# Optimization experiments

Hardware: AMD Instinct MI355X
Metric: run time of the kernel (lower is better)

## Reference

```python
"""Hybrid interleaved decoder trunk: DEPTH layers with alternating token mixers.

Layer i (i even): forgetting attention (FoX). Layer i (i odd): dilated sliding-window
attention with three (window, dilation) head groups merged by softmax denominators.
Every layer is a Conformer-style macaron: half-step SwiGLU -> token mixer -> half-step
SwiGLU. Each sub-layer has pre-RMSNorm plus adaLN shift/scale/gate from the conditioning c.

Inputs:  x (BATCH, SEQ, D_MODEL) f32, c (BATCH, D_MODEL) f32, positions (BATCH, SEQ) int32,
         plus per-layer parameters.
Output:  (BATCH, SEQ, D_MODEL).
"""
import jax, jax.numpy as jnp
from jax import lax

D_MODEL = 1024
BATCH = 8
SEQ = 4096
DEPTH = 4

N_MIXERS = 2
HEAD_DIM = 64
FOX_HEADS = D_MODEL // HEAD_DIM
DIL_HEADS = D_MODEL // HEAD_DIM
DIL_CONFIGS = ((128, 1), (512, 4), (2048, 16))
N_DIL_GROUPS = len(DIL_CONFIGS)
ROPE_THETA = 500000.0
ROPE_DIM = HEAD_DIM // 4
D_FF = 2816
Q_BLOCK = 128
EPS = 1e-6
MACARON_WEIGHT = 0.5
N_SUBLAYERS = 3
N_FOX_LAYERS = (DEPTH + 1) // 2
N_DIL_LAYERS = DEPTH // 2
FOX_IN = 3 * FOX_HEADS * HEAD_DIM + FOX_HEADS
DIL_IN = N_DIL_GROUPS * 3 * DIL_HEADS * HEAD_DIM


def rms_norm(x, g):
    xf = x.astype(jnp.float32)
    y = xf * lax.rsqrt(jnp.mean(xf * xf, axis=-1, keepdims=True) + EPS)
    return (y * g.astype(jnp.float32)).astype(x.dtype)


def modulate(h, shift, scale):
    return h * (1.0 + scale[:, None, :]) + shift[:, None, :]


def swiglu(h, w_gate, w_up, w_down):
    return (jax.nn.silu(h @ w_gate) * (h @ w_up)) @ w_down


def rope_tables(positions):
    half = ROPE_DIM // 2
    inv_freq = ROPE_THETA ** (-(jnp.arange(half, dtype=jnp.float32) * 2.0 / ROPE_DIM))
    ang = positions.astype(jnp.float32)[..., None] * inv_freq
    return jnp.cos(ang)[:, :, None, :], jnp.sin(ang)[:, :, None, :]


def apply_rope(x, cos, sin):
    half = ROPE_DIM // 2
    xr = x[..., :ROPE_DIM].astype(jnp.float32)
    x1, x2 = xr[..., :half], xr[..., half:]
    rot = jnp.concatenate([x1 * cos - x2 * sin, x2 * cos + x1 * sin], axis=-1).astype(x.dtype)
    return jnp.concatenate([rot, x[..., ROPE_DIM:]], axis=-1)


def fox_attention(h, w_in, b_f, q_gain, k_gain, w_out):
    """Forgetting attention: causal softmax with logit[t,s] += sum_{s<j<=t} log f_j, QK-norm, no rotary."""
    B, S, _ = h.shape
    H, hd = FOX_HEADS, HEAD_DIM
    proj = h @ w_in
    qkv = proj[..., : 3 * H * hd].reshape(B, S, 3, H, hd)
    f_logit = proj[..., 3 * H * hd:].astype(jnp.float32) + b_f.astype(jnp.float32)
    q = rms_norm(qkv[:, :, 0], q_gain).transpose(0, 2, 1, 3)
    k = rms_norm(qkv[:, :, 1], k_gain).transpose(0, 2, 1, 3)
    v = qkv[:, :, 2].transpose(0, 2, 1, 3)
    cum = jnp.cumsum(jax.nn.log_sigmoid(f_logit), axis=1).transpose(0, 2, 1)
    scale = hd ** -0.5
    outs = []
    for blk in range(S // Q_BLOCK):
        q0 = blk * Q_BLOCK
        kv_len = q0 + Q_BLOCK
        logits = jnp.einsum("bhqd,bhkd->bhqk", q[:, :, q0:kv_len], k[:, :, :kv_len]).astype(jnp.float32) * scale
        logits = logits + cum[:, :, q0:kv_len, None] - cum[:, :, None, :kv_len]
        q_idx = q0 + jnp.arange(Q_BLOCK)
        k_idx = jnp.arange(kv_len)
        mask = k_idx[None, :] <= q_idx[:, None]
        logits = jnp.where(mask[None, None], logits, -jnp.inf)
        p = jax.nn.softmax(logits, axis=-1).astype(v.dtype)
        outs.append(jnp.einsum("bhqk,bhkd->bhqd", p, v[:, :, :kv_len]))
    o = jnp.concatenate(outs, axis=2).transpose(0, 2, 1, 3).reshape(B, S, H * hd)
    return o @ w_out


def dilated_group(q, k, v, window, dilation):
    """Causal dilated window: query t attends t, t-d, t-2d, ..., t-window (keys gathered by stride).
    Returns output (B,S,H,hd) and log softmax denominator (B,S,H)."""
    B, S, H, hd = q.shape
    n_keys = window // dilation + 1
    offsets = dilation * jnp.arange(n_keys)
    scale = hd ** -0.5

    def block_fn(q0):
        qb = lax.dynamic_slice_in_dim(q, q0, Q_BLOCK, axis=1)
        t = q0 + jnp.arange(Q_BLOCK)
        idx = t[:, None] - offsets[None, :]
        valid = idx >= 0
        idx_c = jnp.maximum(idx, 0)
        kb = jnp.take(k, idx_c, axis=1)
        vb = jnp.take(v, idx_c, axis=1)
        logits = jnp.einsum("bqhd,bqkhd->bhqk", qb, kb).astype(jnp.float32) * scale
        logits = jnp.where(valid[None, None], logits, -jnp.inf)
        lse = jax.nn.logsumexp(logits, axis=-1)
        p = jnp.exp(logits - lse[..., None]).astype(v.dtype)
        ob = jnp.einsum("bhqk,bqkhd->bqhd", p, vb)
        return ob, lse

    starts = jnp.arange(S // Q_BLOCK) * Q_BLOCK
    o, lse = lax.map(block_fn, starts)
    o = o.transpose(1, 0, 2, 3, 4).reshape(B, S, H, hd)
    lse = lse.transpose(1, 0, 3, 2).reshape(B, S, H)
    return o, lse


def dilated_attention(h, cos, sin, w_in, q_gain, k_gain, w_out):
    """LongNet-style mixture of dilations; groups merged per head slot by softmax denominators."""
    B, S, _ = h.shape
    H, hd = DIL_HEADS, HEAD_DIM
    proj = (h @ w_in).reshape(B, S, N_DIL_GROUPS, 3, H, hd)
    outs, lses = [], []
    for g, (window, dilation) in enumerate(DIL_CONFIGS):
        q = apply_rope(rms_norm(proj[:, :, g, 0], q_gain[g]), cos, sin)
        k = apply_rope(rms_norm(proj[:, :, g, 1], k_gain[g]), cos, sin)
        o, lse = dilated_group(q, k, proj[:, :, g, 2], window, dilation)
        outs.append(o)
        lses.append(lse)
    alpha = jax.nn.softmax(jnp.stack(lses, axis=0), axis=0)
    o = jnp.sum(alpha[..., None] * jnp.stack(outs, axis=0).astype(jnp.float32), axis=0).astype(h.dtype)
    return o.reshape(B, S, H * hd) @ w_out


def setup_inputs(seed: int = 0) -> dict:
    key = jax.random.key(seed)
    ks = jax.random.split(key, 20)
    D = D_MODEL
    nrm = jax.random.normal
    x = nrm(ks[0], (BATCH, SEQ, D), jnp.float32)
    c = nrm(ks[1], (BATCH, D), jnp.float32)
    offs = jax.random.randint(ks[2], (BATCH, 1), 0, 4096, dtype=jnp.int32)
    positions = (offs + jnp.arange(SEQ, dtype=jnp.int32)[None, :]).astype(jnp.int32)
    mod_w = nrm(ks[3], (DEPTH, D, N_SUBLAYERS * 3 * D), jnp.float32) * (0.5 * D ** -0.5)
    mod_b = nrm(ks[4], (DEPTH, N_SUBLAYERS * 3 * D), jnp.float32) * 0.01
    norm_g = 1.0 + 0.02 * nrm(ks[5], (DEPTH, N_SUBLAYERS, D), jnp.float32)
    ffn_w_gate = nrm(ks[6], (DEPTH, 2, D, D_FF), jnp.float32) * D ** -0.5
    ffn_w_up = nrm(ks[7], (DEPTH, 2, D, D_FF), jnp.float32) * D ** -0.5
    ffn_w_down = nrm(ks[8], (DEPTH, 2, D_FF, D), jnp.float32) * D_FF ** -0.5
    fox_w_in = nrm(ks[9], (N_FOX_LAYERS, D, FOX_IN), jnp.float32) * D ** -0.5
    fox_b_f = jax.random.uniform(ks[10], (N_FOX_LAYERS, FOX_HEADS), jnp.float32, 1.0, 6.0)
    fox_q_g = 1.0 + 0.02 * nrm(ks[11], (N_FOX_LAYERS, HEAD_DIM), jnp.float32)
    fox_k_g = 1.0 + 0.02 * nrm(ks[12], (N_FOX_LAYERS, HEAD_DIM), jnp.float32)
    fox_w_out = nrm(ks[13], (N_FOX_LAYERS, FOX_HEADS * HEAD_DIM, D), jnp.float32) * (FOX_HEADS * HEAD_DIM) ** -0.5
    dil_w_in = nrm(ks[14], (N_DIL_LAYERS, D, DIL_IN), jnp.float32) * D ** -0.5
    dil_q_g = 1.0 + 0.02 * nrm(ks[15], (N_DIL_LAYERS, N_DIL_GROUPS, HEAD_DIM), jnp.float32)
    dil_k_g = 1.0 + 0.02 * nrm(ks[16], (N_DIL_LAYERS, N_DIL_GROUPS, HEAD_DIM), jnp.float32)
    dil_w_out = nrm(ks[17], (N_DIL_LAYERS, DIL_HEADS * HEAD_DIM, D), jnp.float32) * (DIL_HEADS * HEAD_DIM) ** -0.5
    return {"x": x, "c": c, "positions": positions, "mod_w": mod_w, "mod_b": mod_b,
            "norm_g": norm_g, "ffn_w_gate": ffn_w_gate, "ffn_w_up": ffn_w_up,
            "ffn_w_down": ffn_w_down, "fox_w_in": fox_w_in, "fox_b_f": fox_b_f,
            "fox_q_g": fox_q_g, "fox_k_g": fox_k_g, "fox_w_out": fox_w_out,
            "dil_w_in": dil_w_in, "dil_q_g": dil_q_g, "dil_k_g": dil_k_g, "dil_w_out": dil_w_out}


def reference(x, c, positions, mod_w, mod_b, norm_g, ffn_w_gate, ffn_w_up, ffn_w_down,
              fox_w_in, fox_b_f, fox_q_g, fox_k_g, fox_w_out,
              dil_w_in, dil_q_g, dil_k_g, dil_w_out):
    B = x.shape[0]
    D = x.shape[-1]
    cos, sin = rope_tables(positions)
    c_act = jax.nn.silu(c)
    for i in range(DEPTH):
        mod = (c_act @ mod_w[i] + mod_b[i]).reshape(B, N_SUBLAYERS, 3, D)
        shift, scale, gate = mod[:, :, 0], mod[:, :, 1], mod[:, :, 2]
        h = modulate(rms_norm(x, norm_g[i, 0]), shift[:, 0], scale[:, 0])
        x = x + MACARON_WEIGHT * gate[:, 0, None, :] * swiglu(h, ffn_w_gate[i, 0], ffn_w_up[i, 0], ffn_w_down[i, 0])
        h = modulate(rms_norm(x, norm_g[i, 1]), shift[:, 1], scale[:, 1])
        j = i // N_MIXERS
        if i % N_MIXERS == 0:
            y = fox_attention(h, fox_w_in[j], fox_b_f[j], fox_q_g[j], fox_k_g[j], fox_w_out[j])
        else:
            y = dilated_attention(h, cos, sin, dil_w_in[j], dil_q_g[j], dil_k_g[j], dil_w_out[j])
        x = x + gate[:, 1, None, :] * y
        h = modulate(rms_norm(x, norm_g[i, 2]), shift[:, 2], scale[:, 2])
        x = x + MACARON_WEIGHT * gate[:, 2, None, :] * swiglu(h, ffn_w_gate[i, 1], ffn_w_up[i, 1], ffn_w_down[i, 1])
    return x
```

## Files before the change

kernel.hip:

```cpp
#include <hip/hip_runtime.h>
#include <hip/hip_cooperative_groups.h>
#include <cstdio>
#include <cstdint>
#include <cmath>
namespace cg = cooperative_groups;
namespace pg8 {
#define PG8_LAS __attribute__((address_space(3)))
typedef unsigned short bf16_t;
typedef short bf16x8 __attribute__((ext_vector_type(8)));
typedef float f32x4 __attribute__((ext_vector_type(4)));
typedef unsigned u32x4 __attribute__((ext_vector_type(4)));
constexpr int BM = 256, BK = 64, HALF = 128, HTB = HALF * BK * 2  , STAGE_BYTES = 8 * HTB, NXCD = 8, WGM = 8;

__host__ __device__ __forceinline__ int lds_byte(int r, int c) { const int st = (r >> 4) * 2 + (c >> 5), rr = r & 15, cc = c & 31, ob = rr * 64 + cc * 2; return st * 1024 + (ob ^ (((ob >> 9) & 1) << 5)); }
__host__ __device__ __forceinline__ void stage_rc(int b, int& R, int& C) { const int st = b / 1024, sb = b % 1024, swz = sb ^ (((sb >> 9) & 1) << 5); R = (st >> 1) * 16 + swz / 64; C = (st & 1) * 32 + (swz % 64) / 2; }
__host__ __device__ __forceinline__ int perm32(int rho) { const int n = rho >> 4, i = rho & 15; return 8 * (i >> 2) + 4 * n + (i & 3); }

struct Unit { int pm, pn; };
struct Gemm { const bf16_t* A; const bf16_t* Bt; int M, N, K; };

struct StaticOrder {
    int nM, nN, nwg, G, c;
    __host__ __device__ void init(int M, int N, int G_, int c_) { nM = M / BM; nN = N / BM; nwg = nM * nN; G = G_; c = c_; }
    __host__ __device__ bool next(int i, Unit& u) const {
// ... 123 lines not shown
#pragma unroll
                    for (int bj = 0; bj < 2; ++bj) {
                        const f32x4 v0 = v[bj][0], v1 = v[bj][1];
                        u32x4 w; w.x = cvt_pk_bf16(v0[0], v0[1]); w.y = cvt_pk_bf16(v0[2], v0[3]); w.z = cvt_pk_bf16(v1[0], v1[1]); w.w = cvt_pk_bf16(v1[2], v1[3]);
                        *(u32x4*)(rowp + bj * 32) = w;
                    }
                }
        }
    }
};

struct EpiAny {
    static constexpr bool PERM = true, AFTER_DRAIN = false;
    int kind; EpiSwiGLU s; EpiResid r; EpiQKV q;
    __device__ __forceinline__ void operator()(const f32x4 (&acc)[2][2][4][2], const Unit& u, int wr, int wc, int fr, int fq) const {
        if (kind == 0) s(acc, u, wr, wc, fr, fq); else if (kind == 1) r(acc, u, wr, wc, fr, fq); else q(acc, u, wr, wc, fr, fq);
    }
};
template <class Epi, class Sched, bool ALIGN_EPI = false, bool SP2 = false>
__device__ __forceinline__ void gemm_phase(PG8_LAS unsigned char* lds, const Gemm g, const Sched& S, const Epi& E) {
    int tid_ = threadIdx.x; asm volatile("" : "+v"(tid_)); const int tid = tid_, wid = __builtin_amdgcn_readfirstlane(tid >> 6), lane = tid & 63, wr = wid >> 2, wc = wid & 3, fr = lane & 15, fq = lane >> 4;
    const int K = g.K, nt = K / BK;
    unsigned voffA[2], voffB[2];
#pragma unroll
    for (int i = 0; i < 2; ++i) { int R, C; stage_rc(tid * 16 + i * 8192, R, C); const int Rb = Epi::PERM ? ((R & ~31) + perm32(R & 31)) : R;
        voffA[i] = (unsigned)(R * K + C) * 2u; voffB[i] = (unsigned)(Rb * K + C) * 2u; }
    const size_t kstep = (size_t)(BK * 2);
    const size_t hstep = (size_t)HALF * K * 2;
    const size_t tstep = 2 * hstep;
    const unsigned ldsw = (unsigned)wid * 1024u;
    const int aoff = lds_byte(wr * 64 + fr, fq * 8), boff = lds_byte(wc * 32 + fr, fq * 8);
// ... 111 lines not shown
typedef short v4i16_t __attribute__((ext_vector_type(4)));
typedef float f32x4 __attribute__((ext_vector_type(4)));
typedef float f32x16 __attribute__((ext_vector_type(16)));
typedef unsigned u32x4 __attribute__((ext_vector_type(4)));
constexpr int KOFF = 0, VOFF = 16384, CUM_OFF = 32768, WSF_OFF = 49152, PF_OFF = 51200;
constexpr float LOG2E = 1.4426950408889634f;
__device__ __forceinline__ int crow(int r, int hi) { return (r & 3) + 8 * (r >> 2) + 4 * hi; }
__device__ __forceinline__ unsigned cvtpk(float lo, float hi) { unsigned r; asm volatile("v_cvt_pk_bf16_f32 %0, %1, %2" : "=v"(r) : "v"(lo), "v"(hi)); return r; }
__device__ __forceinline__ s16x4 vtr(const LAS unsigned char* p) { return __builtin_bit_cast(s16x4, __builtin_amdgcn_ds_read_tr16_b64_v4i16((LAS v4i16_t*)p)); }

struct Unit {
    const bf16_t* Q; const bf16_t* K; const bf16_t* V; bf16_t* O;
    long stride;
    int q0, t_lo, t_hi, window;
    int bias;
    float* lse; long lse_stride;
};

__device__ __forceinline__ void unit_run(LAS unsigned char* lds, const Unit& U) {
    int tid_ = threadIdx.x; asm volatile("" : "+v"(tid_)); const int tid = tid_, lane = tid & 63, r32 = lane & 31, hi = lane >> 5;
    const int wid = __builtin_amdgcn_readfirstlane(tid >> 6);
    const int srow = tid >> 3, sch = tid & 7;
    const bf16_t* kg = U.K + (long)srow * U.stride + sch * 8;
    const bf16_t* vg = U.V + (long)srow * U.stride + sch * 8;
    const int kst = KOFF + sch * 1024 + srow * 16;
    const int vst = VOFF + (sch >> 2) * 4096 + srow * 64 + (sch & 3) * 16;
    const int uq = U.q0 + wid * 32 + r32;
    bf16x8 qr[4];
#pragma unroll
    for (int d0 = 0; d0 < 4; ++d0) qr[d0] = *(const bf16x8*)(U.Q + (long)uq * U.stride + d0 * 16 + hi * 8);
// ... 73 lines not shown
            }
            const LAS unsigned char* vp = vp0 + cur * 8192;
#pragma unroll
            for (int ks = 0; ks < 4; ++ks) {
                const s16x4 a0 = vtr(vp + ks * 1024), a1 = vtr(vp + ks * 1024 + 512), c0 = vtr(vp + 4096 + ks * 1024), c1 = vtr(vp + 4096 + ks * 1024 + 512);
                const bf16x8 pa = __builtin_bit_cast(bf16x8, pw[ks]);
                const bf16x8 v0 = (bf16x8){a0[0], a0[1], a0[2], a0[3], a1[0], a1[1], a1[2], a1[3]};
                const bf16x8 v1 = (bf16x8){c0[0], c0[1], c0[2], c0[3], c1[0], c1[1], c1[2], c1[3]};
                o0 = __builtin_amdgcn_mfma_f32_32x32x16_bf16(pa, v0, o0, 0, 0, 0);
                o1 = __builtin_amdgcn_mfma_f32_32x32x16_bf16(pa, v1, o1, 0, 0, 0);
            }
        }
        if (more) { *(LAS u32x4*)(lds + kst + (cur ^ 1) * 8192) = kreg; *(LAS u32x4*)(lds + vst + (cur ^ 1) * 8192) = vreg; }
    }
    l += __shfl_xor(l, 32);
    if (hi == 0) { wsf[32 + r32] = l; if (U.lse) U.lse[(long)uq * U.lse_stride] = m + __builtin_amdgcn_logf(l); }
    bf16_t* Ow = U.O + (long)(U.q0 + wid * 32) * U.stride;
#pragma unroll
    for (int g = 0; g < 4; ++g) {
        const f32x4 lv = *(const LAS f32x4*)(wsf + 32 + 8 * g + 4 * hi);
#pragma unroll
        for (int e = 0; e < 4; ++e) {
            const int r = 4 * g + e; const float rl = 1.0f / lv[e];
            bf16_t* op = Ow + (long)crow(r, hi) * U.stride + r32;
            const unsigned w0 = cvtpk(o0[r] * rl, 0.f), w1 = cvtpk(o1[r] * rl, 0.f);
            op[0] = (bf16_t)(w0 & 0xffffu); op[32] = (bf16_t)(w1 & 0xffffu);
        }
    }
}
#undef LAS
}
#define LAS __attribute__((address_space(3)))
typedef unsigned short bf16_t;
typedef float f32x4 __attribute__((ext_vector_type(4)));
typedef unsigned u32x4 __attribute__((ext_vector_type(4)));
typedef unsigned u32x2 __attribute__((ext_vector_type(2)));

constexpr int NB = 8, SEQ = 4096, DM = 1024, MT = NB * SEQ, FF = 2816, NH = 16, MODN = 9216;
constexpr int NTHREADS = 512, NWAVES = 8;
constexpr float LOG2E = 1.4426950408889634f;
constexpr size_t MiB = (size_t)1 << 20;
constexpr size_t WS_BAR = 0, WS_BAR_BYTES = 16384;
constexpr size_t WS_MOD = 1 * MiB, WS_COS = 3 * MiB, WS_SIN = 4 * MiB, WS_CUM = 5 * MiB, WS_CHT = 7 * MiB, WS_LSE = 8 * MiB;
constexpr size_t WS_W = 16 * MiB, FFN_BLK = (size_t)(2 * FF * DM + DM * FF) * 2, FFN_DOWN_OFF = (size_t)2 * FF * DM * 2;
constexpr size_t WS_FOXIN = WS_W + 8 * FFN_BLK, FOXIN_SZ = (size_t)3072 * DM * 2;
// ... 224 lines not shown
#pragma unroll
        for (int g = 0; g < 3; ++g) {
            const u32x4* p = (const u32x4*)(qkv + (size_t)row * 9216 + g * 3072 + 16 * lane);
            const u32x4 v0 = p[0], v1 = p[1]; const float wg = w[g] * inv;
#pragma unroll
            for (int e = 0; e < 4; ++e) { acc[2 * e] += wg * bflo(v0[e]); acc[2 * e + 1] += wg * bfhi(v0[e]); acc[8 + 2 * e] += wg * bflo(v1[e]); acc[8 + 2 * e + 1] += wg * bfhi(v1[e]); }
        }
        u32x4 o0, o1;
#pragma unroll
        for (int e = 0; e < 4; ++e) { o0[e] = pk2(acc[2 * e], acc[2 * e + 1]); o1[e] = pk2(acc[8 + 2 * e], acc[8 + 2 * e + 1]); }
        u32x4* op = (u32x4*)(hout + (size_t)row * DM + 16 * lane);
        op[0] = o0; op[1] = o1;
    }
}

__device__ __forceinline__ void fox_attn_phase(LAS unsigned char* lds, bf16_t* Qb, const bf16_t* Kb, const bf16_t* Vb, const float* cumloc, const float* chtot) {
    const int tid = fresh_tid(), lane = tid & 63;
    const int G = gridDim.x;
    LAS float* cumL = (LAS float*)(lds + att::CUM_OFF);
    LAS float* pfL = (LAS float*)(lds + att::PF_OFF);
    LAS float* wtL = (LAS float*)(lds + att::PF_OFF + 1024);
    for (int i = 0;; ++i) {
        const int id = i * G + blockIdx.x; if (id >= NB * NH * 16) break;
        const int bh = id & 127, jj = id >> 7, qb = jj ^ ((jj >> 1) & 1);
        __syncthreads();
        {
            float v = (tid < 256) ? chtot[bh * 256 + tid] : 0.f; const float own = v;
#pragma unroll
            for (int off = 1; off < 64; off <<= 1) { const float t = __shfl_up(v, off); if (lane >= off) v += t; }
            if (lane == 63 && tid < 256) wtL[tid >> 6] = v;
            __syncthreads();
            float pre = 0.f;
            for (int w = 0; w < (tid >> 6); ++w) pre += (w < 4) ? wtL[w] : 0.f;
            if (tid < 256) pfL[tid] = v - own + pre;
        }
        __syncthreads();
        const int nk = qb * 256 + 256;
        for (int s = tid; s < nk; s += NTHREADS) cumL[s] = -(cumloc[(size_t)bh * SEQ + s] + pfL[s >> 4]) * LOG2E;
        att::Unit U;
        const size_t base = (size_t)(bh >> 4) * SEQ * DM + (size_t)(bh & 15) * 64;
        U.Q = Qb + base; U.K = Kb + base; U.V = Vb + base; U.O = Qb + base; U.stride = DM;
        U.q0 = qb * 256; U.t_lo = 0; U.t_hi = 4 * qb + 4; U.window = 1 << 30; U.bias = 1; U.lse = nullptr; U.lse_stride = 0;
        att::unit_run(lds, U);
    }
}
__device__ __forceinline__ void dil_attn_phase(LAS unsigned char* lds, bf16_t* qkv, float* lse) {
    const int G = gridDim.x;
    for (int i = 0;; ++i) {
        const int id = i * G + blockIdx.x; if (id >= 4 * NH * 48) break;
        const int sub = id & 15, g = (id >> 4) % 3, h = (id / 48) & 15, bl = id / 768;
        int d, rho, blk;
        if (g == 0) { d = 1; rho = 0; blk = sub; } else if (g == 1) { d = 4; rho = sub >> 2; blk = sub & 3; } else { d = 16; rho = sub; blk = 0; }
        __syncthreads();
        att::Unit U;
        const size_t rowl = (size_t)bl * SEQ + rho;
        bf16_t* qp = qkv + rowl * 9216 + (size_t)g * 3072 + h * 64;
        U.Q = qp; U.K = qp + 1024; U.V = qp + 2048; U.O = qp; U.stride = (long)d * 9216;
        U.q0 = blk * 256; U.t_lo = (4 * blk - 2 > 0) ? 4 * blk - 2 : 0; U.t_hi = 4 * blk + 4; U.window = 128; U.bias = 0;
        U.lse = lse + (rowl * 3 + g) * NH + h; U.lse_stride = (long)d * 48;
        att::unit_run(lds, U);
    }
}

#define XB_TMO      128
#define XB_XCNT(j)  (256  + 64 * (j))
#define XB_XSUB(j)  (1280 + 64 * (j))
#define XB_XGEN(j)  (2304 + 64 * (j))
#define XB_TOP      3328
#define XB_TOPGEN   3392
#define XCD_BAR_WORDS 3456
#define XB_SPIN_CAP (1u << 18)

__device__ __forceinline__ unsigned xb_ld(unsigned* p)              { return __hip_atomic_load(p, __ATOMIC_RELAXED, __HIP_MEMORY_SCOPE_AGENT); }
// ... 51 lines not shown
            __builtin_amdgcn_fence(__ATOMIC_ACQUIRE, "agent");
            asm volatile("s_waitcnt vmcnt(0)" ::: "memory");
        }
    }
    __syncthreads();
}

#ifndef PMASK
#define PMASK 255
#endif
enum { OP_NORM = 0, OP_GU = 1, OP_DOWN = 2, OP_QKV = 3, OP_ATT = 4, OP_OUT = 5, OP_PROJ = 6, OP_DATT = 7, OP_MERGE = 8 };
constexpr int N_PHASES = 1 + 2 * 10 + 2 * 14;

typedef const Args __attribute__((address_space(4))) CArgs;
__device__ __forceinline__ CArgs& fresh_args() { unsigned long long p = (unsigned long long)__builtin_amdgcn_kernarg_segment_ptr(); asm volatile("" : "+s"(p)); return *(CArgs*)p; }
__device__ __forceinline__ void run_phase(LAS unsigned char* lds, int ph) {
    CArgs& a = fresh_args();
    if (ph == 0) { if (PMASK & 1) prologue_phase(a, lds); return; }
    int p = ph - 1, layer = 0, n;
    for (;;) { n = (layer & 1) ? 14 : 10; if (p < n) break; p -= n; ++layer; }
    const bool dil = (layer & 1) != 0; const int j = layer >> 1;
    int op, sub, hb = 0, ffn = 0;
    if (p < 3) { sub = 0; ffn = 0; op = p; }
    else if (p >= n - 3) { sub = 2; ffn = 1; op = p - (n - 3); }
    else { sub = 1; const int q = p - 3;
        if (!dil) op = (q == 0) ? OP_NORM : (q == 1) ? OP_QKV : (q == 2) ? OP_ATT : OP_OUT;
        else if (q == 0) op = OP_NORM; else if (q == 7) op = OP_OUT; else { hb = (q - 1) / 3; const int r = (q - 1) % 3; op = (r == 0) ? OP_PROJ : (r == 1) ? OP_DATT : OP_MERGE; } }
    unsigned char* ws = a.ws;
    const float* x0 = (const float*)a.in[0];
    float* xo = a.out;
    const bool first = (layer == 0 && sub == 0);
// ... 13 lines not shown
        pg8::Gemm gm; pg8::StaticOrder S; pg8::EpiAny E;
        E.kind = 0; E.s.Hd = BIG; E.r.xin = xin; E.r.xout = xo; E.r.coef = modl + 2 * DM;
        E.q.out = BIG; E.q.fox = 1; E.q.qg = nullptr; E.q.kg = nullptr; E.q.cs = nullptr; E.q.sn = nullptr;
        if (op == OP_GU) { gm = pg8::Gemm{HB, (const bf16_t*)(ws + WS_W + (size_t)f * FFN_BLK), MT, 2 * FF, DM}; E.kind = 0; }
        else if (op == OP_DOWN) { gm = pg8::Gemm{BIG, (const bf16_t*)(ws + WS_W + (size_t)f * FFN_BLK + FFN_DOWN_OFF), MT, DM, FF}; E.kind = 1; }
        else if (op == OP_OUT) { E.kind = 1;
            if (!dil) gm = pg8::Gemm{BIG, (const bf16_t*)(ws + WS_FOXOUT + (size_t)j * OUT_SZ), MT, DM, DM};
            else gm = pg8::Gemm{HB, (const bf16_t*)(ws + WS_DILOUT + (size_t)j * OUT_SZ), MT, DM, DM}; }
        else if (op == OP_QKV) { E.kind = 2;
            gm = pg8::Gemm{HB, (const bf16_t*)(ws + WS_FOXIN + (size_t)j * FOXIN_SZ), MT, 3072, DM};
            E.q.qg = (const float*)a.in[11] + j * 64; E.q.kg = (const float*)a.in[12] + j * 64; }
        else { E.kind = 2; E.q.fox = 0;
            gm = pg8::Gemm{HB + (size_t)hb * (MT / 2) * DM, (const bf16_t*)(ws + WS_DILIN + (size_t)j * DILIN_SZ), MT / 2, 9216, DM};
            E.q.qg = (const float*)a.in[15] + j * 192; E.q.kg = (const float*)a.in[16] + j * 192;
            E.q.cs = (const float*)(ws + WS_COS) + (size_t)hb * (MT / 2) * 8; E.q.sn = (const float*)(ws + WS_SIN) + (size_t)hb * (MT / 2) * 8; }
        S.init(gm.M, gm.N, G, bid);
        pg8::gemm_phase<pg8::EpiAny, pg8::StaticOrder, true, true>(lds, gm, S, E);
    } else if (op == OP_ATT && (PMASK & 32)) {
        fox_attn_phase(lds, BIG, BIG + (size_t)MT * DM, BIG + (size_t)2 * MT * DM, (const float*)(ws + WS_CUM), (const float*)(ws + WS_CHT));
    } else if (op == OP_DATT && (PMASK & 64)) {
        dil_attn_phase(lds, BIG, (float*)(ws + WS_LSE));
    } else if (op == OP_MERGE && (PMASK & 128)) {
        merge_phase(BIG, (const float*)(ws + WS_LSE), HB + (size_t)hb * (MT / 2) * DM);
    }
}

#ifndef REP_MASK
#define REP_MASK 0
#endif
#ifndef SYNC_REP
#define SYNC_REP 1
#endif
__device__ __forceinline__ int phase_op(int ph) {
    if (ph == 0) return 9;
    int p = ph - 1, layer = 0, n;
    for (;;) { n = (layer & 1) ? 14 : 10; if (p < n) break; p -= n; ++layer; }
// ... 7 lines not shown
#ifndef MK_COOP
#define MK_COOP 1
#endif

__global__ void __launch_bounds__(NTHREADS, 2) mk_fwd(Args a) {
    extern __shared__ __attribute__((aligned(16))) unsigned char lds_raw[];
    LAS unsigned char* lds = (LAS unsigned char*)lds_raw;
    volatile LAS unsigned* misc = (volatile LAS unsigned*)(lds + LDS_BYTES - 64);
    if (threadIdx.x < 16) misc[threadIdx.x] = 0u;
    __syncthreads();
    XcdBarrier bar = xcd_barrier_post((unsigned*)(fresh_args().ws + WS_BAR), misc);
    const int lo = fresh_args().ph_lo;
    for (int ph = lo;; ++ph) {
#if REP_MASK
        const int nrep = ((REP_MASK >> phase_op(ph)) & 1) ? 2 : 1;
        for (int rep = 0; rep < nrep; ++rep) { run_phase(lds, ph); __syncthreads(); }
#else
        run_phase(lds, ph);
#endif
        if (ph + 1 >= fresh_args().ph_hi) break;
        for (int sr = 0; sr < SYNC_REP; ++sr) { if (ph == lo) cg::this_grid().sync(); else xcd_barrier(bar); }
    }
}

extern "C" void kernel_launch(void* const* d_in, const int* in_sizes, int n_in, void* d_out, int out_size, void* d_ws, size_t ws_size, hipStream_t stream) {
    static int grid = 0;
    if (grid == 0) {
        if (n_in != 18 || out_size != MT * DM || ws_size < WS_END) { fprintf(stderr, "kernel_launch: unexpected shapes (n_in %d, out %d, ws %zu; need ws >= %zu)\n", n_in, out_size, ws_size, (size_t)WS_END); grid = -1; return; }
        int dev = 0, cus = 0, per_cu = 0;
        if (hipGetDevice(&dev) != hipSuccess || hipDeviceGetAttribute(&cus, hipDeviceAttributeMultiprocessorCount, dev) != hipSuccess) { grid = -1; return; }
        if (hipFuncSetAttribute((const void*)mk_fwd, hipFuncAttributeMaxDynamicSharedMemorySize, LDS_BYTES) != hipSuccess) { fprintf(stderr, "kernel_launch: hipFuncSetAttribute failed\n"); grid = -1; return; }
        if (hipOccupancyMaxActiveBlocksPerMultiprocessor(&per_cu, (const void*)mk_fwd, NTHREADS, LDS_BYTES) != hipSuccess || per_cu < 1) { per_cu = 1; (void)hipGetLastError(); }
        grid = cus * per_cu;
// ... 19 lines not shown
```

Baseline: 8.976 ms.

## Replace FoX attention unit with pipelined triple-buffered DMA flash-attention kernel

Swaps the generic att::unit_run path for FoX layers with a new hand-scheduled attention unit. It loads K/V straight into LDS through a three-slot ring, interleaves QK^T and PV MFMAs with exp2 and packing work, and uses lazy max rescaling gated by a threshold. The forget-gate bias is stored per 64-key chunk as an offset plus a chunk total to cut per-element work. It also adds a 'dry' flag so repeated phases skip stores during REP_MASK timing experiments. The change brings a lot of complex inline-asm scheduling and numerical risk from the deferred rescaling.

```diff
diff --git a/kernel.hip b/kernel.hip
--- a/kernel.hip
+++ b/kernel.hip
@@ -1,5 +1,6 @@
 #include <hip/hip_runtime.h>
 #include <hip/hip_cooperative_groups.h>
+#include <hip/hip_bf16.h>
 #include <cstdio>
 #include <cstdint>
 #include <cmath>
@@ -161,7 +162,7 @@
     static constexpr bool PERM = true, AFTER_DRAIN = false;
     int kind; EpiSwiGLU s; EpiResid r; EpiQKV q;
     __device__ __forceinline__ void operator()(const f32x4 (&acc)[2][2][4][2], const Unit& u, int wr, int wc, int fr, int fq) const {
-        if (kind == 0) s(acc, u, wr, wc, fr, fq); else if (kind == 1) r(acc, u, wr, wc, fr, fq); else q(acc, u, wr, wc, fr, fq);
+        if (kind == 0) s(acc, u, wr, wc, fr, fq); else if (kind == 1) r(acc, u, wr, wc, fr, fq); else if (kind == 2) q(acc, u, wr, wc, fr, fq);
     }
 };
 template <class Epi, class Sched, bool ALIGN_EPI = false, bool SP2 = false>
@@ -303,6 +304,7 @@
     long stride;
     int q0, t_lo, t_hi, window;
     int bias;
+    int dry;
     float* lse; long lse_stride;
 };
 
@@ -406,7 +408,8 @@
         if (more) { *(LAS u32x4*)(lds + kst + (cur ^ 1) * 8192) = kreg; *(LAS u32x4*)(lds + vst + (cur ^ 1) * 8192) = vreg; }
     }
     l += __shfl_xor(l, 32);
-    if (hi == 0) { wsf[32 + r32] = l; if (U.lse) U.lse[(long)uq * U.lse_stride] = m + __builtin_amdgcn_logf(l); }
+    if (hi == 0) { wsf[32 + r32] = l; if (U.lse && !U.dry) U.lse[(long)uq * U.lse_stride] = m + __builtin_amdgcn_logf(l); }
+    if (U.dry) return;
     bf16_t* Ow = U.O + (long)(U.q0 + wid * 32) * U.stride;
 #pragma unroll
     for (int g = 0; g < 4; ++g) {
@@ -421,6 +424,241 @@
     }
 }
 #undef LAS
+}
+namespace fatt {
+using bf16=__hip_bfloat16;
+using bf16x8=__attribute__((ext_vector_type(8)))short;
+using s16x4=__attribute__((ext_vector_type(4)))short;
+using f32x16=__attribute__((ext_vector_type(16)))float;
+using u32x4=__attribute__((ext_vector_type(4)))unsigned;
+constexpr int BATCH=8,NHEAD=16,SEQ=4096,D=64,DM=NHEAD*D;
+constexpr int NW=8,QBLK=32,QB=QBLK*NW,KVBLK=64,NQB=SEQ/QB;
+constexpr int ATTN_PITCH=DM, ATTN_UNIT_ROWS=QB;
+__device__ __forceinline__ int crow(int r,int hi){return (r&3)+8*(r>>2)+4*hi;}
+#define SBAR() __builtin_amdgcn_sched_barrier(0)
+__device__ __forceinline__ void cmask(f32x16&p0,f32x16&p1,int jb,int qrel,int hi){
+  const float NEG=-INFINITY; int kb=64*jb+4*hi;
+  #pragma unroll
+  for(int r=0;r<16;++r){int kv=kb+(r&3)+8*(r>>2); if(kv>qrel)p0[r]=NEG; if(kv+32>qrel)p1[r]=NEG;}
+}
+
+constexpr int NSLOT=3, SLOTB=8192;
+constexpr int LDS_K=0, LDS_V=NSLOT*SLOTB, LDS_WS=2*NSLOT*SLOTB, LDS_OST=LDS_WS+NW*64*4, LDS_BYTES=LDS_OST+NW*4096;
+constexpr int D_OFF=LDS_BYTES, CT_OFF=D_OFF+16384+256, PFX_OFF=CT_OFF+512, WT_OFF=PFX_OFF+1024, FOX_LDS_BYTES=WT_OFF+64;
+constexpr float C2=0.125f*1.4426950408889634f;
+__device__ __forceinline__ void glds16(const void*gsrc,unsigned lds_dst){unsigned keep;
+  asm volatile("s_mov_b32 %0, m0\n\ts_mov_b32 m0, %2\n\ts_nop 0\n\tglobal_load_lds_dwordx4 %1, off\n\ts_mov_b32 m0, %0":"=&s"(keep):"v"(gsrc),"s"(lds_dst):"memory");}
+__device__ __forceinline__ float max3f(float a,float b,float c){float r;asm("v_max3_f32 %0, %1, %2, %3":"=v"(r):"v"(a),"v"(b),"v"(c));return r;}
+__device__ __forceinline__ float max2f(float a,float b){float r;asm("v_max_f32_e32 %0, %1, %2":"=v"(r):"v"(a),"v"(b));return r;}
+__device__ __forceinline__ float fadd_s(float a,float b){float r;asm("v_add_f32_e32 %0, %1, %2":"=v"(r):"v"(a),"v"(b));return r;}
+__device__ __forceinline__ float fsub_s(float a,float b){float r;asm("v_sub_f32_e32 %0, %1, %2":"=v"(r):"v"(a),"v"(b));return r;}
+typedef float f32x2_t __attribute__((ext_vector_type(2))); typedef __bf16 bf16x2_t __attribute__((ext_vector_type(2)));
+__device__ __forceinline__ unsigned cvtpk_s(float lo,float hi){f32x2_t v={lo,hi};bf16x2_t b=__builtin_convertvector(v,bf16x2_t);return __builtin_bit_cast(unsigned,b);}
+#define WAIT_BAR(N) asm volatile("s_waitcnt vmcnt(" #N ") lgkmcnt(0)\n\ts_barrier":::"memory")
+
+__device__ __forceinline__ void qkt(f32x16&p0,f32x16&p1,const char*Kslot,const bf16x8*qr,const f32x16&negm,int r32,int hi){
+  const char*kb=Kslot+hi*1024+r32*16;
+  #pragma unroll
+  for(int d0=0;d0<4;++d0){
+    const bf16x8 b0=*reinterpret_cast<const bf16x8*>(kb+d0*2048);
+    const bf16x8 b1=*reinterpret_cast<const bf16x8*>(kb+d0*2048+512);
+    if(d0==0){p0=__builtin_amdgcn_mfma_f32_32x32x16_bf16(b0,qr[0],negm,0,0,0);p1=__builtin_amdgcn_mfma_f32_32x32x16_bf16(b1,qr[0],negm,0,0,0);}
+    else{p0=__builtin_amdgcn_mfma_f32_32x32x16_bf16(b0,qr[d0],p0,0,0,0);p1=__builtin_amdgcn_mfma_f32_32x32x16_bf16(b1,qr[d0],p1,0,0,0);}}
+}
+typedef __attribute__((address_space(3))) const char* lds_cptr;
+typedef short v4i16_t __attribute__((ext_vector_type(4)));
+typedef float f32x4v __attribute__((ext_vector_type(4)));
+__device__ __forceinline__ void kload8(bf16x8*kf,lds_cptr kp){
+  kf[0]=*(const __attribute__((address_space(3))) bf16x8*)(kp);      kf[1]=*(const __attribute__((address_space(3))) bf16x8*)(kp+512);
+  kf[2]=*(const __attribute__((address_space(3))) bf16x8*)(kp+2048); kf[3]=*(const __attribute__((address_space(3))) bf16x8*)(kp+2560);
+  kf[4]=*(const __attribute__((address_space(3))) bf16x8*)(kp+4096); kf[5]=*(const __attribute__((address_space(3))) bf16x8*)(kp+4608);
+  kf[6]=*(const __attribute__((address_space(3))) bf16x8*)(kp+6144); kf[7]=*(const __attribute__((address_space(3))) bf16x8*)(kp+6656);
+}
+__device__ __forceinline__ void kload2(bf16x8*kf,lds_cptr kp,int j){ kf[2*j]=*(const __attribute__((address_space(3))) bf16x8*)(kp+j*2048); kf[2*j+1]=*(const __attribute__((address_space(3))) bf16x8*)(kp+j*2048+512); }
+__device__ __forceinline__ s16x4 vtr(lds_cptr p){ return __builtin_bit_cast(s16x4,__builtin_amdgcn_ds_read_tr16_b64_v4i16((__attribute__((address_space(3))) v4i16_t*)p)); }
+__device__ __forceinline__ float rowmax(const f32x16&p0,const f32x16&p1){
+  float a=max3f(p0[0],p0[1],p1[0]),b=max3f(p0[2],p0[3],p1[1]);a=max3f(a,p1[2],p1[3]);
+  #pragma unroll
+  for(int r=4;r<16;r+=4){a=max3f(a,p0[r],p0[r+1]);b=max3f(b,p0[r+2],p0[r+3]);a=max3f(a,p1[r],p1[r+1]);b=max3f(b,p1[r+2],p1[r+3]);}
+  const float m=max2f(a,b);
+  auto rr=__builtin_amdgcn_permlane32_swap(__float_as_uint(m),__float_as_uint(m),false,false);
+  return max2f(__uint_as_float(rr[0]),__uint_as_float(rr[1]));
+}
+__device__ __forceinline__ void pv(f32x16*o,int vb,bf16x8 pa0,bf16x8 pa1,bf16x8 pa2,bf16x8 pa3){
+  #pragma unroll
+  for(int d0=0;d0<2;++d0){s16x4 lo[4],hi[4];
+    #pragma unroll
+    for(int ks=0;ks<4;++ks){
+      asm volatile("ds_read_b64_tr_b16 %0,%1 offset:%c2":"=&v"(lo[ks]):"v"(vb),"i"(d0*4096+ks*1024):"memory");
+      asm volatile("ds_read_b64_tr_b16 %0,%1 offset:%c2":"=&v"(hi[ks]):"v"(vb),"i"(d0*4096+ks*1024+512):"memory");}
+    asm volatile("s_waitcnt lgkmcnt(0)":::"memory");SBAR();
+    #define PK(k) (bf16x8){lo[k][0],lo[k][1],lo[k][2],lo[k][3],hi[k][0],hi[k][1],hi[k][2],hi[k][3]}
+    o[d0]=__builtin_amdgcn_mfma_f32_32x32x16_bf16(pa0,PK(0),o[d0],0,0,0);
+    o[d0]=__builtin_amdgcn_mfma_f32_32x32x16_bf16(pa1,PK(1),o[d0],0,0,0);
+    o[d0]=__builtin_amdgcn_mfma_f32_32x32x16_bf16(pa2,PK(2),o[d0],0,0,0);
+    o[d0]=__builtin_amdgcn_mfma_f32_32x32x16_bf16(pa3,PK(3),o[d0],0,0,0);
+    #undef PK
+  }
+}
+
+#ifndef ATTN_STORE16
+#define ATTN_STORE16(p,v) (*(u32x4*)(p)=(v))
+#endif
+template<int THRL> __device__ __forceinline__ void attn_unit(int b,int h,int qb,const bf16*Q,const bf16*__restrict__ K,const bf16*__restrict__ V,bf16*O,char*shm){
+  int tid_=threadIdx.x; asm volatile("":"+v"(tid_)); const int tid=tid_,lane=tid&63,r32=lane&31,hi=lane>>5; const int wid=__builtin_amdgcn_readfirstlane(tid>>6);
+  const long rowbase=(long)b*SEQ; const int q0=qb*QB;
+  const bf16*Qw=Q+(rowbase+q0+wid*QBLK)*DM+h*D;
+  const bf16*Kh=K+rowbase*DM+h*D,*Vh=V+rowbase*DM+h*D;
+  const unsigned lds0=(unsigned)(uintptr_t)shm;
+  float*wsf=(float*)(shm+LDS_WS)+wid*64;
+  const bf16*ksrc=Kh+(long)lane*DM+wid*8;
+  const bf16*vsrc=Vh+(long)(16*(wid&3)+(lane>>2))*DM+(wid>>2)*32+(lane&3)*8;
+  const unsigned kdst=lds0+LDS_K+wid*1024, vdst=lds0+LDS_V+wid*1024;
+  #define DMA_K(t,slot) glds16(ksrc+(long)(t)*KVBLK*DM,(unsigned)__builtin_amdgcn_readfirstlane(kdst+(slot)))
+  #define DMA_V(t,slot) glds16(vsrc+(long)(t)*KVBLK*DM,(unsigned)__builtin_amdgcn_readfirstlane(vdst+(slot)))
+  const int vb0=(int)(lds0+LDS_V)+((lane>>4)&1)*32+(lane&3)*8+(4*hi+((lane&15)>>2))*64;
+  const char*Kbase=shm+LDS_K; bf16x8 kf[8];
+  typedef __attribute__((address_space(3))) const float* lds_fptr; typedef __attribute__((address_space(3))) const f32x4v* lds_f4ptr;
+  const lds_cptr shm3=(lds_cptr)shm; const lds_fptr dLh=(lds_fptr)(shm3+D_OFF)+4*hi; const lds_fptr ctL=(lds_fptr)(shm3+CT_OFF); const lds_cptr kp0=shm3+LDS_K+hi*1024+r32*16; const lds_cptr vp0=shm3+LDS_V+((lane>>4)&1)*32+(lane&3)*8+(4*hi+((lane&15)>>2))*64;
+  const int NT=(q0+QB)/KVBLK;
+  DMA_K(0,0);DMA_V(0,0);DMA_K(1,SLOTB);
+  bf16x8 qr[4];
+  #pragma unroll
+  for(int d0=0;d0<4;++d0)qr[d0]=*reinterpret_cast<const bf16x8*>(&Qw[(long)r32*DM+d0*16+hi*8]);
+  float mhat=0.f,l_reg=0.f;f32x16 o[2];o[0]=f32x16{};o[1]=f32x16{};float cmv=ctL[0]; float ctn=ctL[1];
+  #define DLD(t,j) (*(lds_f4ptr)(dLh+64*(t)+8*(j)))
+  const int qrel=wid*QBLK+r32;
+  #define CMASK(P0,P1,t) do{int jb_=(t)-(NT-4); if(jb_>=0)cmask(P0,P1,jb_,qrel,hi);}while(0)
+  bool resc=false;
+  #define START(P0,P1) do{ const float rm=fadd_s(rowmax(P0,P1),cmv); resc=false; mhat=fadd_s(mhat,rm); cmv=fsub_s(cmv,rm); \
+    _Pragma("unroll") for(int j_=0;j_<4;++j_){ const f32x4v dv_=DLD(0,j_); _Pragma("unroll") for(int e_=0;e_<4;++e_)P0[4*j_+e_]=__builtin_amdgcn_exp2f(P0[4*j_+e_]+(dv_[e_]+cmv)); } }while(0)
+  #define RESC() do{ if(resc){ asm volatile("s_waitcnt lgkmcnt(0)":::"memory"); \
+      _Pragma("unroll") for(int d_=0;d_<2;++d_) _Pragma("unroll") for(int r=0;r<16;++r)o[d_][r]*=wsf[crow(r,hi)]; } }while(0)
+  f32x16 pA0,pA1,pB0,pB1;
+  int sl_prev=0,sl_cur=0,sl_next=SLOTB;
+  #define ROT() do{sl_prev=sl_cur;sl_cur=sl_next;sl_next=(sl_next==(NSLOT-1)*SLOTB)?0:sl_next+SLOTB;}while(0)
+  DMA_K(2,2*SLOTB);
+  WAIT_BAR(3);
+  qkt(pA0,pA1,Kbase,qr,f32x16{},r32,hi);asm volatile("s_nop 15\n\ts_nop 7":"+v"(pA0),"+v"(pA1));CMASK(pA0,pA1,0);
+  START(pA0,pA1);
+  _Pragma("unroll") for(int j_=0;j_<4;++j_){ const f32x4v dv_=DLD(0,4+j_); _Pragma("unroll") for(int e_=0;e_<4;++e_)pA1[4*j_+e_]=__builtin_amdgcn_exp2f(pA1[4*j_+e_]+(dv_[e_]+cmv)); }
+  WAIT_BAR(0);
+  DMA_K(3,0);DMA_V(1,SLOTB);
+  ROT();
+  kload8(kf,kp0+sl_cur);
+  WAIT_BAR(2);
+  s16x4 vlo[8],vhi[8]; u32x4 pw0,pw1,pw2,pw3;
+  #define PKW(P,B) cvtpk_s(P[B],P[B+1])
+  #define PAF(k) __builtin_bit_cast(bf16x8,pw##k)
+  #define VFR(i) (bf16x8){vlo[i][0],vlo[i][1],vlo[i][2],vlo[i][3],vhi[i][0],vhi[i][1],vhi[i][2],vhi[i][3]}
+  #define PIN(x) asm volatile("":"+v"(x))
+  #define MX3(a,b,c) __builtin_fmaxf(__builtin_fmaxf((a),(b)),(c))
+  #define GAPA(MF,A0,A1,A2,A3,W0,W1,PW) do{ MF; sacc+=A0; sacc+=A1; sacc+=A2; sacc+=A3; PIN(sacc); W0; W1; PIN(PW); SBAR(); }while(0)
+  #define EX(v) __builtin_amdgcn_exp2f(v)
+  #define GAPB(MF,X,B,DC,DN,JN) do{ MF; dA_=dA_+cmv; X[B]=EX(X[B]+dA_[0]); X[B+1]=EX(X[B+1]+dA_[1]); X[B+2]=EX(X[B+2]+dA_[2]); X[B+3]=EX(X[B+3]+dA_[3]); dA_=dp_[2*(JN)]; PIN(X); SBAR(); }while(0)
+  #define VRD(i) do{ vlo[i]=vtr(vp_+(((i)>>2)*4096+((i)&3)*1024)); vhi[i]=vtr(vp_+(((i)>>2)*4096+((i)&3)*1024+512)); }while(0)
+  #define KRD(G,j) do{ if(G){ kload2(kf,kp0+sl_next,j); SBAR(); } }while(0)
+  #define STEP(C0,C1,P0,P1,t,GK,GV,GL) do{ SBAR(); \
+    cmv=fsub_s(ctn,mhat); ctn=ctL[(t)+1]; \
+    const lds_f4ptr dp_=(lds_f4ptr)(dLh+64*(t)); f32x4v dA_; \
+    const lds_cptr vp_=vp0+sl_prev; \
+    VRD(0); SBAR(); float sacc=(P0[0]+P0[1]); \
+    GAPA(C0=__builtin_amdgcn_mfma_f32_32x32x16_bf16(kf[0],qr[0],f32x16{},0,0,0), P0[2],P0[3],P0[4],P0[5],     pw0[0]=PKW(P0,0), pw0[1]=PKW(P0,2), pw0); \
+    VRD(4); SBAR(); GAPA(C1=__builtin_amdgcn_mfma_f32_32x32x16_bf16(kf[1],qr[0],f32x16{},0,0,0), P0[6],P0[7],P0[8],P0[9],     pw0[2]=PKW(P0,4), pw0[3]=PKW(P0,6), pw0); \
+    VRD(1); SBAR(); GAPA(C0=__builtin_amdgcn_mfma_f32_32x32x16_bf16(kf[2],qr[1],C0,0,0,0),   P0[10],P0[11],P0[12],P0[13], pw1[0]=PKW(P0,8), pw1[1]=PKW(P0,10), pw1); \
+    VRD(5); SBAR(); GAPA(C1=__builtin_amdgcn_mfma_f32_32x32x16_bf16(kf[3],qr[1],C1,0,0,0),   P0[14],P0[15],P1[0],P1[1],   pw1[2]=PKW(P0,12),pw1[3]=PKW(P0,14), pw1); \
+    VRD(2); SBAR(); GAPA(C0=__builtin_amdgcn_mfma_f32_32x32x16_bf16(kf[4],qr[2],C0,0,0,0),   P1[2],P1[3],P1[4],P1[5],     pw2[0]=PKW(P1,0), pw2[1]=PKW(P1,2), pw2); \
+    VRD(6); SBAR(); GAPA(C1=__builtin_amdgcn_mfma_f32_32x32x16_bf16(kf[5],qr[2],C1,0,0,0),   P1[6],P1[7],P1[8],P1[9],     pw2[2]=PKW(P1,4), pw2[3]=PKW(P1,6), pw2); \
+    VRD(3); SBAR(); GAPA(C0=__builtin_amdgcn_mfma_f32_32x32x16_bf16(kf[6],qr[3],C0,0,0,0),   P1[10],P1[11],P1[12],P1[13], pw3[0]=PKW(P1,8), pw3[1]=PKW(P1,10), pw3); \
+    VRD(7); SBAR(); GAPA(C1=__builtin_amdgcn_mfma_f32_32x32x16_bf16(kf[7],qr[3],C1,0,0,0),   P1[14],P1[15],0.f,0.f,       pw3[2]=PKW(P1,12),pw3[3]=PKW(P1,14), pw3); \
+    l_reg+=sacc; \
+    if(GK){DMA_K((t)+3,sl_cur);} if(GV){DMA_V((t)+1,sl_next);} dA_=dp_[0]; \
+    CMASK(C0,C1,t); \
+    { float a=MX3(C0[0],C0[1],C1[0]),b=MX3(C0[2],C0[3],C1[1]); a=MX3(a,C1[2],C1[3]); \
+      _Pragma("unroll") for(int r=4;r<16;r+=4){a=MX3(a,C0[r],C0[r+1]);b=MX3(b,C0[r+2],C0[r+3]);a=MX3(a,C1[r],C1[r+1]);b=MX3(b,C1[r+2],C1[r+3]);} \
+      float rm=__builtin_fmaxf(a,b); { auto rr=__builtin_amdgcn_permlane32_swap(__float_as_uint(rm),__float_as_uint(rm),false,false); rm=__builtin_fmaxf(__uint_as_float(rr[0]),__uint_as_float(rr[1])); } \
+      rm+=cmv; resc=false; \
+      if(__builtin_expect(__any(rm>(float)THRL),0)){ const float dl=__builtin_fmaxf(rm,0.f); mhat+=dl; cmv-=dl; \
+        const float f=__builtin_amdgcn_exp2f(-dl); l_reg*=f; if(hi==0)wsf[r32]=f; resc=true; } } \
+    SBAR(); \
+    GAPB(o[0]=__builtin_amdgcn_mfma_f32_32x32x16_bf16(PAF(0),VFR(0),o[0],0,0,0), C0,0,dA_,dB_,1); \
+    GAPB(o[1]=__builtin_amdgcn_mfma_f32_32x32x16_bf16(PAF(0),VFR(4),o[1],0,0,0), C0,4,dB_,dA_,2); \
+    KRD(GL,0); GAPB(o[0]=__builtin_amdgcn_mfma_f32_32x32x16_bf16(PAF(1),VFR(1),o[0],0,0,0), C0,8,dA_,dB_,3); \
+    KRD(GL,1); GAPB(o[1]=__builtin_amdgcn_mfma_f32_32x32x16_bf16(PAF(1),VFR(5),o[1],0,0,0), C0,12,dB_,dA_,4); \
+    KRD(GL,2); GAPB(o[0]=__builtin_amdgcn_mfma_f32_32x32x16_bf16(PAF(2),VFR(2),o[0],0,0,0), C1,0,dA_,dB_,5); \
+    KRD(GL,3); GAPB(o[1]=__builtin_amdgcn_mfma_f32_32x32x16_bf16(PAF(2),VFR(6),o[1],0,0,0), C1,4,dB_,dA_,6); \
+    GAPB(o[0]=__builtin_amdgcn_mfma_f32_32x32x16_bf16(PAF(3),VFR(3),o[0],0,0,0), C1,8,dA_,dB_,7); \
+    GAPB(o[1]=__builtin_amdgcn_mfma_f32_32x32x16_bf16(PAF(3),VFR(7),o[1],0,0,0), C1,12,dB_,dA_,7); \
+    }while(0)
+  int t=1;
+  #undef CMASK
+  #define CMASK(P0,P1,t) do{}while(0)
+  for(;t+5<NT;t+=2){
+    STEP(pB0,pB1,pA0,pA1,t,true,true,true);     WAIT_BAR(2); RESC(); ROT();
+    STEP(pA0,pA1,pB0,pB1,t+1,true,true,true);   WAIT_BAR(2); RESC(); ROT();
+  }
+  #undef CMASK
+  #define CMASK(P0,P1,t) do{int jb_=(t)-(NT-4); if(jb_>=0)cmask(P0,P1,jb_,qrel,hi);}while(0)
+  #define ENDW(tt) do{ if((tt)+3<NT){WAIT_BAR(2);} else if((tt)+2<NT){WAIT_BAR(1);} else {WAIT_BAR(0);} }while(0)
+  for(;t+1<NT;t+=2){
+    STEP(pB0,pB1,pA0,pA1,t,(t+3<NT),(t+1<NT),(t+1<NT));       ENDW(t);   RESC(); ROT();
+    STEP(pA0,pA1,pB0,pB1,t+1,(t+4<NT),(t+2<NT),(t+2<NT));     ENDW(t+1); RESC(); ROT();
+  }
+  STEP(pB0,pB1,pA0,pA1,NT-1,false,false,false); RESC();
+  { float sacc=pB0[0]+pB0[1]; _Pragma("unroll") for(int r=2;r<16;++r)sacc+=pB0[r]; _Pragma("unroll") for(int r=0;r<16;++r)sacc+=pB1[r]; l_reg+=sacc;
+    pw0=(u32x4){PKW(pB0,0),PKW(pB0,2),PKW(pB0,4),PKW(pB0,6)};pw1=(u32x4){PKW(pB0,8),PKW(pB0,10),PKW(pB0,12),PKW(pB0,14)};pw2=(u32x4){PKW(pB1,0),PKW(pB1,2),PKW(pB1,4),PKW(pB1,6)};pw3=(u32x4){PKW(pB1,8),PKW(pB1,10),PKW(pB1,12),PKW(pB1,14)};
+    SBAR(); pv(o,vb0+sl_cur,PAF(0),PAF(1),PAF(2),PAF(3)); }
+  #undef PKW
+  #undef PAF
+  #undef VFR
+  #undef PIN
+  #undef MX3
+  #undef GAPA
+  #undef GAPB
+  #undef EX
+  #undef VRD
+  #undef KRD
+  #undef STEP
+  #undef ENDW
+  {auto rr=__builtin_amdgcn_permlane32_swap(__float_as_uint(l_reg),__float_as_uint(l_reg),false,false);l_reg=__uint_as_float(rr[0])+__uint_as_float(rr[1]);}
+  if(hi==0)wsf[32+r32]=l_reg;asm volatile("s_waitcnt lgkmcnt(0)":::"memory");
+  float rli[16];
+  #pragma unroll
+  for(int r=0;r<16;++r)rli[r]=__builtin_amdgcn_rcpf(wsf[32+crow(r,hi)]);
+  bf16*Ow=O+(rowbase+q0+wid*QBLK)*DM+h*D;
+  { bf16*stg=(bf16*)(shm+LDS_OST)+wid*2048;
+    #pragma unroll
+    for(int r=0;r<16;++r){const int orow=crow(r,hi);
+      #pragma unroll
+      for(int d0=0;d0<2;++d0)stg[orow*64+d0*32+r32]=__float2bfloat16(o[d0][r]*rli[r]);}
+    asm volatile("s_waitcnt lgkmcnt(0)":::"memory");
+    #pragma unroll
+    for(int i=0;i<4;++i){const int row=i*8+(lane>>3),ch=lane&7; const u32x4 v=*(const u32x4*)(stg+row*64+ch*8); ATTN_STORE16(Ow+(long)row*DM+ch*8,v);} }
+  asm volatile("s_waitcnt lgkmcnt(0)\n\ts_barrier":::"memory");
+  #undef DMA_K
+  #undef DLD
+  #undef DMA_V
+  #undef CMASK
+  #undef START
+  #undef RESC
+  #undef ROT
+}
+constexpr int ATTN_LDS_BYTES=LDS_BYTES;
+struct AttnTensors { const bf16* Q; const bf16* K; const bf16* V; bf16* O; };
+struct AttnUnit { int bh; int qb; };
+struct StaticOrder {
+  int vcu;
+  __device__ __forceinline__ explicit StaticOrder(int grid,int block):vcu((block%8)*(grid/8)+block/8){}
+  __device__ __forceinline__ bool next(int i,AttnUnit&u)const{ if(i>=4)return false; const int s=vcu&7; u.bh=vcu>>3; u.qb=(i==0)?s:(i==1)?15-s:(i==2)?16+s:31-s; return true; }
+  __device__ __forceinline__ void a_ready(const AttnUnit&)const{}
+  __device__ __forceinline__ void done(const AttnUnit&)const{}
+};
+template<class Sched,int THRL=8> __device__ __forceinline__ void attn_phase(char*lds,const AttnTensors&T,const Sched&S){
+  AttnUnit u;
+  for(int i=0;S.next(i,u);++i){ S.a_ready(u); attn_unit<THRL>(u.bh/NHEAD,u.bh%NHEAD,u.qb,T.Q,T.K,T.V,T.O,lds); S.done(u); }
+}
+#undef SBAR
+#undef WAIT_BAR
 }
 #define LAS __attribute__((address_space(3)))
 typedef unsigned short bf16_t;
@@ -675,12 +913,13 @@
     }
 }
 
-__device__ __forceinline__ void fox_attn_phase(LAS unsigned char* lds, bf16_t* Qb, const bf16_t* Kb, const bf16_t* Vb, const float* cumloc, const float* chtot) {
+__device__ __forceinline__ void fox_attn_phase(int dry, LAS unsigned char* lds, bf16_t* Qb, const bf16_t* Kb, const bf16_t* Vb, const float* cumloc, const float* chtot) {
     const int tid = fresh_tid(), lane = tid & 63;
     const int G = gridDim.x;
-    LAS float* cumL = (LAS float*)(lds + att::CUM_OFF);
-    LAS float* pfL = (LAS float*)(lds + att::PF_OFF);
-    LAS float* wtL = (LAS float*)(lds + att::PF_OFF + 1024);
+    LAS float* dL = (LAS float*)(lds + fatt::D_OFF);
+    LAS float* ctL = (LAS float*)(lds + fatt::CT_OFF);
+    LAS float* pfL = (LAS float*)(lds + fatt::PFX_OFF);
+    LAS float* wtL = (LAS float*)(lds + fatt::WT_OFF);
     for (int i = 0;; ++i) {
         const int id = i * G + blockIdx.x; if (id >= NB * NH * 16) break;
         const int bh = id & 127, jj = id >> 7, qb = jj ^ ((jj >> 1) & 1);
@@ -697,15 +936,19 @@
         }
         __syncthreads();
         const int nk = qb * 256 + 256;
-        for (int s = tid; s < nk; s += NTHREADS) cumL[s] = -(cumloc[(size_t)bh * SEQ + s] + pfL[s >> 4]) * LOG2E;
-        att::Unit U;
-        const size_t base = (size_t)(bh >> 4) * SEQ * DM + (size_t)(bh & 15) * 64;
-        U.Q = Qb + base; U.K = Kb + base; U.V = Vb + base; U.O = Qb + base; U.stride = DM;
-        U.q0 = qb * 256; U.t_lo = 0; U.t_hi = 4 * qb + 4; U.window = 1 << 30; U.bias = 1; U.lse = nullptr; U.lse_stride = 0;
-        att::unit_run(lds, U);
-    }
-}
-__device__ __forceinline__ void dil_attn_phase(LAS unsigned char* lds, bf16_t* qkv, float* lse) {
+        for (int s = tid; s < nk; s += NTHREADS) {
+            const int se = s | 63;
+            const float a = -(cumloc[(size_t)bh * SEQ + s] + pfL[s >> 4]) * LOG2E;
+            const float c = -(cumloc[(size_t)bh * SEQ + se] + pfL[se >> 4]) * LOG2E;
+            dL[s] = a - c;
+            if (s == se) ctL[s >> 6] = c;
+        }
+        if (tid == 0) ctL[nk >> 6] = 0.f;
+        __syncthreads();
+        fatt::attn_unit<8>(bh >> 4, bh & 15, qb, (const fatt::bf16*)Qb, (const fatt::bf16*)Kb, (const fatt::bf16*)Vb, (fatt::bf16*)Qb, (char*)(unsigned char*)lds);
+    }
+}
+__device__ __forceinline__ void dil_attn_phase(int dry, LAS unsigned char* lds, bf16_t* qkv, float* lse) {
     const int G = gridDim.x;
     for (int i = 0;; ++i) {
         const int id = i * G + blockIdx.x; if (id >= 4 * NH * 48) break;
@@ -717,7 +960,7 @@
         const size_t rowl = (size_t)bl * SEQ + rho;
         bf16_t* qp = qkv + rowl * 9216 + (size_t)g * 3072 + h * 64;
         U.Q = qp; U.K = qp + 1024; U.V = qp + 2048; U.O = qp; U.stride = (long)d * 9216;
-        U.q0 = blk * 256; U.t_lo = (4 * blk - 2 > 0) ? 4 * blk - 2 : 0; U.t_hi = 4 * blk + 4; U.window = 128; U.bias = 0;
+        U.q0 = blk * 256; U.t_lo = (4 * blk - 2 > 0) ? 4 * blk - 2 : 0; U.t_hi = 4 * blk + 4; U.window = 128; U.bias = 0; U.dry = dry;
         U.lse = lse + (rowl * 3 + g) * NH + h; U.lse_stride = (long)d * 48;
         att::unit_run(lds, U);
     }
@@ -799,7 +1042,7 @@
 
 typedef const Args __attribute__((address_space(4))) CArgs;
 __device__ __forceinline__ CArgs& fresh_args() { unsigned long long p = (unsigned long long)__builtin_amdgcn_kernarg_segment_ptr(); asm volatile("" : "+s"(p)); return *(CArgs*)p; }
-__device__ __forceinline__ void run_phase(LAS unsigned char* lds, int ph) {
+__device__ __forceinline__ void run_phase(LAS unsigned char* lds, int ph, int dry) {
     CArgs& a = fresh_args();
     if (ph == 0) { if (PMASK & 1) prologue_phase(a, lds); return; }
     int p = ph - 1, layer = 0, n;
@@ -843,12 +1086,13 @@
             gm = pg8::Gemm{HB + (size_t)hb * (MT / 2) * DM, (const bf16_t*)(ws + WS_DILIN + (size_t)j * DILIN_SZ), MT / 2, 9216, DM};
             E.q.qg = (const float*)a.in[15] + j * 192; E.q.kg = (const float*)a.in[16] + j * 192;
             E.q.cs = (const float*)(ws + WS_COS) + (size_t)hb * (MT / 2) * 8; E.q.sn = (const float*)(ws + WS_SIN) + (size_t)hb * (MT / 2) * 8; }
+        if (dry) E.kind = 3;
         S.init(gm.M, gm.N, G, bid);
         pg8::gemm_phase<pg8::EpiAny, pg8::StaticOrder, true, true>(lds, gm, S, E);
     } else if (op == OP_ATT && (PMASK & 32)) {
-        fox_attn_phase(lds, BIG, BIG + (size_t)MT * DM, BIG + (size_t)2 * MT * DM, (const float*)(ws + WS_CUM), (const float*)(ws + WS_CHT));
+        fox_attn_phase(dry, lds, BIG, BIG + (size_t)MT * DM, BIG + (size_t)2 * MT * DM, (const float*)(ws + WS_CUM), (const float*)(ws + WS_CHT));
     } else if (op == OP_DATT && (PMASK & 64)) {
-        dil_attn_phase(lds, BIG, (float*)(ws + WS_LSE));
+        dil_attn_phase(dry, lds, BIG, (float*)(ws + WS_LSE));
     } else if (op == OP_MERGE && (PMASK & 128)) {
         merge_phase(BIG, (const float*)(ws + WS_LSE), HB + (size_t)hb * (MT / 2) * DM);
     }
@@ -886,9 +1130,9 @@
     for (int ph = lo;; ++ph) {
 #if REP_MASK
         const int nrep = ((REP_MASK >> phase_op(ph)) & 1) ? 2 : 1;
-        for (int rep = 0; rep < nrep; ++rep) { run_phase(lds, ph); __syncthreads(); }
+        for (int rep = 0; rep < nrep; ++rep) { run_phase(lds, ph, (rep + 1 < nrep) ? 1 : 0); __syncthreads(); }
 #else
-        run_phase(lds, ph);
+        run_phase(lds, ph, 0);
 #endif
         if (ph + 1 >= fresh_args().ph_hi) break;
         for (int sr = 0; sr < SYNC_REP; ++sr) { if (ph == lo) cg::this_grid().sync(); else xcd_barrier(bar); }
```

Result: no change. 8.935 ms (-0.5%).
